# Kernel optimization log

Hardware: AMD Instinct MI355X
Metric: run time of the kernel (lower is better)

Reference implementation:

```python
import math
import jax, jax.numpy as jnp
from jax import lax

D_MODEL = 1024
BATCH = 2
SEQ = 8192
DEPTH = 4

GRID_W = 64
CTX_LEN = 256

N_ATTN_LAYERS = (DEPTH + 1) // 2
N_SSM_LAYERS = DEPTH // 2

ATTN_WIDTH = D_MODEL // 2
HEAD_DIM = 64
N_Q_HEADS = ATTN_WIDTH // HEAD_DIM
N_KV_HEADS = 2
Q_PER_KV = N_Q_HEADS // N_KV_HEADS
KV_WIDTH = N_KV_HEADS * HEAD_DIM
Q_BLOCK = 128
ROPE_THETA = 10000.0
GMLP_WIDTH = D_MODEL // 2
GMLP_CHUNK = 128
GMLP_GROUPS = 4
GMLP_GROUP_DIM = GMLP_WIDTH // GMLP_GROUPS
MIX_IN = ATTN_WIDTH + 2 * KV_WIDTH + 2 * GMLP_WIDTH
MIX_OUT = ATTN_WIDTH + GMLP_WIDTH
SSM_INNER = 2 * D_MODEL
SSM_HEAD_DIM = 64
SSM_HEADS = SSM_INNER // SSM_HEAD_DIM
SSM_GROUPS = 4
SSM_STATE = 128
SSM_CONV = 3
SSM_CHUNK = 128
SSM_BC_WIDTH = SSM_GROUPS * SSM_STATE
SSM_CONV_DIM = SSM_INNER + 2 * SSM_BC_WIDTH
SSM_IN = SSM_INNER + SSM_CONV_DIM + 2 * SSM_HEADS
FFN_HIDDEN = -(-8 * D_MODEL // (3 * 256)) * 256
NORM_EPS = 1e-6


def rms_norm(x, g):
    xf = x.astype(jnp.float32)
    y = xf * lax.rsqrt(jnp.mean(xf * xf, axis=-1, keepdims=True) + NORM_EPS)
    return (y * g.astype(jnp.float32)).astype(x.dtype)


def adaln(cond, w, b):
    return jnp.split(jax.nn.silu(cond) @ w + b, 6, axis=-1)


def modulate(h, shift, scale):
    return h * (1 + scale) + shift


def axial_rope_tables(rows):
    t = jnp.arange(rows * GRID_W)
    row = (t // GRID_W).astype(jnp.float32)
    col = (t % GRID_W).astype(jnp.float32)
    n_freq = HEAD_DIM // 4
    inv = ROPE_THETA ** (-jnp.arange(n_freq, dtype=jnp.float32) / n_freq)
    ang = jnp.concatenate([row[:, None] * inv, col[:, None] * inv], axis=-1)
    return jnp.cos(ang), jnp.sin(ang)


def apply_rope(x, cos, sin):
    half = HEAD_DIM // 2
    x1 = x[..., :half].astype(jnp.float32)
    x2 = x[..., half:].astype(jnp.float32)
    cs = cos[None, :, None, :]
    sn = sin[None, :, None, :]
    return jnp.concatenate([x1 * cs - x2 * sn, x2 * cs + x1 * sn], axis=-1).astype(x.dtype)


def gqa_attend(q, k, v):
    s = jnp.einsum("bqkgd,btkd->bkgqt", q, k).astype(jnp.float32) * (HEAD_DIM ** -0.5)
    p = jax.nn.softmax(s, axis=-1).astype(v.dtype)
    return jnp.einsum("bkgqt,btkd->bqkgd", p, v)


def latent_attention(q, k, v, k_ctx, v_ctx):
    b, s = q.shape[:2]
    k_all = jnp.concatenate([k_ctx, k], axis=1)
    v_all = jnp.concatenate([v_ctx, v], axis=1)
    qb = q.reshape(b, s // Q_BLOCK, Q_BLOCK, N_KV_HEADS, Q_PER_KV, HEAD_DIM).transpose(1, 0, 2, 3, 4, 5)
    o = lax.map(lambda qi: gqa_attend(qi, k_all, v_all), qb)
    return o.transpose(1, 0, 2, 3, 4, 5).reshape(b, s, ATTN_WIDTH)


def spatial_gating(u, v, norm_g, w_s, b_s):
    b, l, _ = u.shape
    vn = rms_norm(v.reshape(b, l, GMLP_GROUPS, GMLP_GROUP_DIM), norm_g.reshape(GMLP_GROUPS, GMLP_GROUP_DIM))
    vc = vn.reshape(b, l // GMLP_CHUNK, GMLP_CHUNK, GMLP_GROUPS, GMLP_GROUP_DIM)
    s = jnp.einsum("gpq,bnqgc->bnpgc", w_s, vc) + b_s.T[None, None, :, :, None]
    return u * s.reshape(b, l, GMLP_WIDTH)


def attn_gmlp_mixer(hx, hc, w_in, w_out, q_g, k_g, sgu_g, sgu_w, sgu_b, cos, sin):
    def project(h):
        b, l = h.shape[:2]
        p = h @ w_in
        q, k, v, gm = jnp.split(p, [ATTN_WIDTH, ATTN_WIDTH + KV_WIDTH, ATTN_WIDTH + 2 * KV_WIDTH], axis=-1)
        q = rms_norm(q.reshape(b, l, N_Q_HEADS, HEAD_DIM), q_g)
        k = rms_norm(k.reshape(b, l, N_KV_HEADS, HEAD_DIM), k_g)
        v = v.reshape(b, l, N_KV_HEADS, HEAD_DIM)
        gu, gv = jnp.split(jax.nn.gelu(gm), 2, axis=-1)
        return q, k, v, gu, gv

    b, l = hx.shape[:2]
    lc = hc.shape[1]
    qx, kx, vx, ux, gx = project(hx)
    qc, kc, vc, uc, gc = project(hc)
    qx = apply_rope(qx, cos, sin)
    kx = apply_rope(kx, cos, sin)
    att_x = latent_attention(qx.reshape(b, l, N_KV_HEADS, Q_PER_KV, HEAD_DIM), kx, vx, kc, vc)
    att_c = gqa_attend(qc.reshape(b, lc, N_KV_HEADS, Q_PER_KV, HEAD_DIM), kc, vc).reshape(b, lc, ATTN_WIDTH)
    sg_x = spatial_gating(ux, gx, sgu_g, sgu_w, sgu_b)
    sg_c = spatial_gating(uc, gc, sgu_g, sgu_w, sgu_b)
    out_x = jnp.concatenate([att_x, sg_x], axis=-1) @ w_out
    out_c = jnp.concatenate([att_c, sg_c], axis=-1) @ w_out
    return out_x, out_c


def depthwise_conv(x, w, b):
    k = w.shape[0]
    y = lax.conv_general_dilated(x, w[:, None, :].astype(x.dtype), window_strides=(1,),
                                 padding=[((k - 1) // 2, k // 2)],
                                 dimension_numbers=("NWC", "WIO", "NWC"),
                                 feature_group_count=x.shape[-1])
    return y + b


def ssd_scan(x, dt, a, bm, cm, h0):
    b, l, h, p = x.shape
    g, n = bm.shape[2], bm.shape[3]
    r = h // g
    nc = l // SSM_CHUNK
    L = SSM_CHUNK
    xd = (x * dt[..., None]).reshape(b, nc, L, g, r, p)
    da = (dt * a).reshape(b, nc, L, g, r).transpose(0, 3, 4, 1, 2)
    bc = bm.reshape(b, nc, L, g, n)
    cc = cm.reshape(b, nc, L, g, n)
    a_cs = jnp.cumsum(da, axis=-1)
    lower = jnp.tril(jnp.ones((L, L), dtype=bool))
    seg = jnp.where(lower, a_cs[..., :, None] - a_cs[..., None, :], -jnp.inf)
    decay_in = jnp.exp(seg)
    cb = jnp.einsum("bclgn,bcsgn->bgcls", cc, bc)
    y_diag = jnp.einsum("bgcls,bgrcls,bcsgrp->bclgrp", cb, decay_in, xd)
    decay_to_end = jnp.exp(a_cs[..., -1:] - a_cs)
    chunk_states = jnp.einsum("bcsgn,bgrcs,bcsgrp->cbgrpn", bc, decay_to_end, xd)
    chunk_decay = jnp.exp(a_cs[..., -1]).transpose(3, 0, 1, 2)

    def step(state, inp):
        s_c, dec = inp
        return state * dec[..., None, None] + s_c, state

    h_final, h_start = lax.scan(step, h0.reshape(b, g, r, p, n), (chunk_states, chunk_decay))
    y_off = jnp.einsum("bclgn,cbgrpn,bgrcl->bclgrp", cc, h_start, jnp.exp(a_cs))
    y = (y_diag + y_off).reshape(b, l, h, p)
    return y, h_final.reshape(b, h, p, n)


def maybe_flip(t, rev):
    return jnp.flip(t, axis=1) if rev else t


def ssd_mixer(hx, hc, w_in, conv_w, conv_b, dt_bias, a_log, d_skip, norm_g, w_out):
    a = -jnp.exp(a_log.astype(jnp.float32))

    def prep(h):
        b, l = h.shape[:2]
        p = h @ w_in
        z, xbc, dt = jnp.split(p, [SSM_INNER, SSM_INNER + SSM_CONV_DIM], axis=-1)
        xbc = jax.nn.silu(depthwise_conv(xbc, conv_w, conv_b))
        xs, bm, cm = jnp.split(xbc, [SSM_INNER, SSM_INNER + SSM_BC_WIDTH], axis=-1)
        xs = xs.reshape(b, l, SSM_HEADS, SSM_HEAD_DIM).astype(jnp.float32)
        bm = bm.reshape(b, l, SSM_GROUPS, SSM_STATE).astype(jnp.float32)
        cm = cm.reshape(b, l, SSM_GROUPS, SSM_STATE).astype(jnp.float32)
        dt = jax.nn.softplus(dt.astype(jnp.float32).reshape(b, l, 2, SSM_HEADS) + dt_bias.astype(jnp.float32))
        return z, xs, bm, cm, dt

    zx, xx, bx, cx, dtx = prep(hx)
    zc, xc, bc, cc, dtc = prep(hc)
    b = hx.shape[0]
    d = d_skip.astype(jnp.float32)[:, None]
    y_x = d * xx
    y_c = d * xc
    for direction in range(2):
        rev = direction == 1
        h0 = jnp.zeros((b, SSM_HEADS, SSM_HEAD_DIM, SSM_STATE), jnp.float32)
        yc_d, hc_d = ssd_scan(maybe_flip(xc, rev), maybe_flip(dtc[:, :, direction], rev), a[direction],
                              maybe_flip(bc, rev), maybe_flip(cc, rev), h0)
        yx_d, _ = ssd_scan(maybe_flip(xx, rev), maybe_flip(dtx[:, :, direction], rev), a[direction],
                           maybe_flip(bx, rev), maybe_flip(cx, rev), hc_d)
        y_c = y_c + maybe_flip(yc_d, rev)
        y_x = y_x + maybe_flip(yx_d, rev)

    def finish(y, z):
        b_, l_ = z.shape[:2]
        y = y.reshape(b_, l_, SSM_INNER) * jax.nn.silu(z.astype(jnp.float32))
        y = rms_norm(y.reshape(b_, l_, SSM_GROUPS, SSM_INNER // SSM_GROUPS),
                     norm_g.reshape(SSM_GROUPS, SSM_INNER // SSM_GROUPS)).reshape(b_, l_, SSM_INNER)
        return y.astype(z.dtype) @ w_out

    return finish(y_x, zx), finish(y_c, zc)


def swiglu(h, w_in, w_out):
    g, u = jnp.split(h @ w_in, 2, axis=-1)
    return (jax.nn.silu(g) * u) @ w_out


def setup_inputs(seed: int = 0) -> dict:
    key = jax.random.key(seed)
    ks = jax.random.split(key, 28)
    f32 = jnp.float32

    def nrm(k, shape, fan_in):
        return jax.random.normal(k, shape, f32) * fan_in ** -0.5

    def gain(k, shape):
        return 1.0 + 0.05 * jax.random.normal(k, shape, f32)

    dt0 = jnp.exp(jax.random.uniform(ks[22], (N_SSM_LAYERS, 2, SSM_HEADS), f32, math.log(1e-3), math.log(1e-1)))
    return {
        "x": jax.random.normal(ks[0], (BATCH, SEQ, D_MODEL), f32),
        "c": jax.random.normal(ks[1], (BATCH, D_MODEL), f32),
        "ctx": jax.random.normal(ks[2], (BATCH, CTX_LEN, D_MODEL), f32),
        "c_ctx": jax.random.normal(ks[3], (D_MODEL,), f32),
        "ada_w": nrm(ks[4], (DEPTH, D_MODEL, 6 * D_MODEL), D_MODEL),
        "ada_b": 0.02 * jax.random.normal(ks[5], (DEPTH, 6 * D_MODEL), f32),
        "norm1_g": gain(ks[6], (DEPTH, D_MODEL)),
        "norm2_g": gain(ks[7], (DEPTH, D_MODEL)),
        "ffn_w_in": nrm(ks[8], (DEPTH, D_MODEL, 2 * FFN_HIDDEN), D_MODEL),
        "ffn_w_out": nrm(ks[9], (DEPTH, FFN_HIDDEN, D_MODEL), FFN_HIDDEN),
        "mix_w_in": nrm(ks[10], (N_ATTN_LAYERS, D_MODEL, MIX_IN), D_MODEL),
        "mix_w_out": nrm(ks[11], (N_ATTN_LAYERS, MIX_OUT, D_MODEL), MIX_OUT),
        "q_norm_g": gain(ks[12], (N_ATTN_LAYERS, HEAD_DIM)),
        "k_norm_g": gain(ks[13], (N_ATTN_LAYERS, HEAD_DIM)),
        "sgu_norm_g": gain(ks[14], (N_ATTN_LAYERS, GMLP_WIDTH)),
        "sgu_w": nrm(ks[15], (N_ATTN_LAYERS, GMLP_GROUPS, GMLP_CHUNK, GMLP_CHUNK), GMLP_CHUNK),
        "sgu_b": gain(ks[16], (N_ATTN_LAYERS, GMLP_GROUPS, GMLP_CHUNK)),
        "ssm_w_in": nrm(ks[17], (N_SSM_LAYERS, D_MODEL, SSM_IN), D_MODEL),
        "ssm_conv_w": nrm(ks[18], (N_SSM_LAYERS, SSM_CONV, SSM_CONV_DIM), SSM_CONV),
        "ssm_conv_b": 0.02 * jax.random.normal(ks[19], (N_SSM_LAYERS, SSM_CONV_DIM), f32),
        "ssm_dt_bias": dt0 + jnp.log(-jnp.expm1(-dt0)),
        "ssm_a_log": jnp.log(jax.random.uniform(ks[20], (N_SSM_LAYERS, 2, SSM_HEADS), f32, 1.0, 16.0)),
        "ssm_d": gain(ks[21], (N_SSM_LAYERS, SSM_HEADS)),
        "ssm_norm_g": gain(ks[23], (N_SSM_LAYERS, SSM_INNER)),
        "ssm_w_out": nrm(ks[24], (N_SSM_LAYERS, SSM_INNER, D_MODEL), SSM_INNER),
    }


# ... rest of the reference not shown
```

## Files before the change

### kernel.hip

```cpp
#include <hip/hip_runtime.h>
#include <hip/hip_cooperative_groups.h>
#include <cstdio>
#include <cstdint>
namespace cg = cooperative_groups;

typedef unsigned short bf16_t;
typedef short bf16x8 __attribute__((ext_vector_type(8)));
typedef short bf16x4 __attribute__((ext_vector_type(4)));
typedef float f32x4 __attribute__((ext_vector_type(4)));
typedef unsigned u32x4 __attribute__((ext_vector_type(4)));
typedef unsigned u32x2 __attribute__((ext_vector_type(2)));

constexpr int D = 1024, NB = 2, SEQ = 8192, CTX = 256;
constexpr int ML = NB * SEQ;
constexpr int MC = NB * CTX;
constexpr int MT = ML + MC;
constexpr int TALL = CTX + SEQ;
constexpr int FFH = 2816;
constexpr int MIXIN = 1792;
constexpr int SSMIN = 5184, SSMIN_PAD = 5248;
constexpr int SSI = 2048;
constexpr float EPS = 1e-6f;

constexpr size_t MB = 1024 * 1024;
constexpr size_t WS_MOD = 0;
constexpr size_t WS_ROPE = 1 * MB;
constexpr size_t WS_XCTX = 3 * MB;
constexpr size_t WS_SGW = 5 * MB + 512 * 1024;
constexpr size_t WS_BAR = 7 * MB;
constexpr size_t WS_WT = 8 * MB;
constexpr size_t WT_FFNIN = 0;
constexpr size_t WT_FFNOUT = WT_FFNIN + (size_t)5632 * 1024 * 2;
constexpr size_t WT_MIXIN = WT_FFNOUT + (size_t)1024 * 2816 * 2;
constexpr size_t WT_MIXOUT = WT_MIXIN + (size_t)SSMIN_PAD * 1024 * 2;
constexpr size_t WT_END = WT_MIXOUT + (size_t)1024 * 2048 * 2;
constexpr size_t WS_R0 = WS_WT + ((WT_END + MB - 1) / MB) * MB;
constexpr size_t SZ_XBC = (size_t)MT * 3072 * 2;
constexpr size_t SZ_HN = (size_t)MT * 1024 * 2;
constexpr size_t WS_XBC = WS_R0;
constexpr size_t WS_HN = WS_XBC + SZ_XBC;
constexpr size_t WS_YF = WS_XBC;
constexpr size_t WS_YB = WS_YF + (size_t)MT * 2048 * 2;
constexpr size_t WS_R1 = WS_HN + SZ_HN;
constexpr size_t WS_Z = WS_R1;
constexpr size_t WS_XT = WS_Z + (size_t)MT * 2048 * 2;
constexpr size_t WS_BN = WS_XT + (size_t)MT * 2048 * 2;
constexpr size_t WS_CN = WS_BN + (size_t)MT * 512 * 2;
constexpr size_t WS_BT = WS_CN + (size_t)MT * 512 * 2;
constexpr size_t WS_DT = WS_BT + (size_t)MT * 512 * 2;
constexpr size_t WS_END_ODD = WS_DT + (size_t)MT * 64 * 4;
constexpr size_t WS_Q = WS_R1;
constexpr size_t WS_K = WS_Q + (size_t)MT * 512 * 2;
constexpr size_t WS_VT = WS_K + (size_t)MT * 128 * 2;
constexpr size_t WS_U = WS_VT + (size_t)MT * 128 * 2;
constexpr size_t WS_GVT = WS_U + (size_t)MT * 512 * 2;
// ... 252 lines not shown
        const float* gsrc = (tn < 4 ? p.q_norm_g : p.k_norm_g) + j2 * 64;
        const float* cosT = (const float*)(p.ws + WS_ROPE);
        const float* sinT = cosT + 8192 * 32;
#pragma unroll
        for (int i = 0; i < MI; ++i) {
            const int row = m0 + wave * 16 * MI + i * 16 + l16;
#pragma unroll
            for (int hh = 0; hh < 2; ++hh) {
                float ss = 0.f;
#pragma unroll
                for (int j = 0; j < 4; ++j) { const f32x4 v = acc[i][hh * 4 + j]; ss += v[0] * v[0] + v[1] * v[1] + v[2] * v[2] + v[3] * v[3]; }
                ss += __shfl_xor(ss, 16); ss += __shfl_xor(ss, 32);
                const float rstd = rsqrtf(ss * (1.f / 64.f) + EPS);
                f32x4 y[4];
#pragma unroll
                for (int j = 0; j < 4; ++j) {
                    const f32x4 gv = *(const f32x4*)(gsrc + j * 16 + quad * 4);
                    y[j] = acc[i][hh * 4 + j] * rstd * gv;
                }
                if (row < ML) {
                    const int s = row & (SEQ - 1);
#pragma unroll
                    for (int j = 0; j < 2; ++j) {
                        const f32x4 cs = *(const f32x4*)(cosT + (size_t)s * 32 + j * 16 + quad * 4);
                        const f32x4 sn = *(const f32x4*)(sinT + (size_t)s * 32 + j * 16 + quad * 4);
                        const f32x4 x1 = y[j], x2 = y[j + 2];
                        y[j] = x1 * cs - x2 * sn;
                        y[j + 2] = x2 * cs + x1 * sn;
                    }
                }
                if (tn < 4) {
                    bf16_t* q = (bf16_t*)(p.ws + WS_Q) + (size_t)row * 512 + (tn * 2 + hh) * 64;
#pragma unroll
                    for (int j = 0; j < 4; ++j) st4bf(q + j * 16 + quad * 4, y[j][0] * 0.125f, y[j][1] * 0.125f, y[j][2] * 0.125f, y[j][3] * 0.125f);
                } else {
                    const int b = row < ML ? (row >> 13) : ((row - ML) >> 8);
                    const int t = row < ML ? CTX + (row & (SEQ - 1)) : ((row - ML) & (CTX - 1));
                    bf16_t* k = (bf16_t*)(p.ws + WS_K) + ((size_t)b * TALL + t) * 128 + hh * 64;
#pragma unroll
                    for (int j = 0; j < 4; ++j) st4bf(k + j * 16 + quad * 4, y[j][0], y[j][1], y[j][2], y[j][3]);
                }
            }
        }
    } else if (tn == 5) {
        bf16_t* vt = (bf16_t*)(p.ws + WS_VT);
#pragma unroll
        for (int i = 0; i < MI; ++i) {
            const int row = m0 + wave * 16 * MI + i * 16 + l16;
            const int b = row < ML ? (row >> 13) : ((row - ML) >> 8);
            const int t = row < ML ? CTX + (row & (SEQ - 1)) : ((row - ML) & (CTX - 1));
#pragma unroll
            for (int j = 0; j < 8; ++j) {
                const int kh = j >> 2;
#pragma unroll
                for (int r = 0; r < 4; ++r) {
                    const int d = (j & 3) * 16 + quad * 4 + r;
                    vt[((size_t)(b * 2 + kh) * 64 + d) * TALL + t] = f2bf(acc[i][j][r]);
                }
            }
        }
    } else if (tn < 10) {
        bf16_t* u = (bf16_t*)(p.ws + WS_U);
#pragma unroll
        for (int i = 0; i < MI; ++i) {
            const int row = m0 + wave * 16 * MI + i * 16 + l16;
#pragma unroll
            for (int j = 0; j < 8; ++j) {
// ... 9 lines not shown
        for (int i = 0; i < MI; ++i) {
            const int row = m0 + wave * 16 * MI + i * 16 + l16;
            float ss = 0.f;
#pragma unroll
            for (int j = 0; j < 8; ++j) {
                f32x4 v = acc[i][j];
                v[0] = geluf(v[0]); v[1] = geluf(v[1]); v[2] = geluf(v[2]); v[3] = geluf(v[3]);
                acc[i][j] = v;
                ss += v[0] * v[0] + v[1] * v[1] + v[2] * v[2] + v[3] * v[3];
            }
            ss += __shfl_xor(ss, 16); ss += __shfl_xor(ss, 32);
            const float rstd = rsqrtf(ss * (1.f / 128.f) + EPS);
            const int chunk = row >> 7, pt = row & 127;
#pragma unroll
            for (int j = 0; j < 8; ++j) {
                const f32x4 gv = *(const f32x4*)(gn + j * 16 + quad * 4);
#pragma unroll
                for (int r = 0; r < 4; ++r) {
                    const int cc = g * 128 + j * 16 + quad * 4 + r;
                    gvt[((size_t)chunk * 512 + cc) * 128 + pt] = f2bf(acc[i][j][r] * rstd * gv[r]);
                }
            }
        }
    }
}

template <int MI>
__device__ __forceinline__ void epi_ssmin(CParams& p, int j2, int m0, int tn, const f32x4 (&acc)[MI][8]) {
    const int lane = tid_() & 63, wave = tid_() >> 6, l16 = lane & 15, quad = lane >> 4;
#pragma unroll
    for (int i = 0; i < MI; ++i) {
        const int row = m0 + wave * 16 * MI + i * 16 + l16;
        if (tn < 16) {
            bf16_t* z = (bf16_t*)(p.ws + WS_Z) + (size_t)row * 2048 + tn * 128;
#pragma unroll
            for (int j = 0; j < 8; ++j) { const f32x4 v = acc[i][j]; st4bf(z + j * 16 + quad * 4, siluf(v[0]), siluf(v[1]), siluf(v[2]), siluf(v[3])); }
        } else if (tn < 40) {
            bf16_t* xb = (bf16_t*)(p.ws + WS_XBC) + (size_t)row * 3072 + (tn - 16) * 128;
#pragma unroll
            for (int j = 0; j < 8; ++j) { const f32x4 v = acc[i][j]; st4bf(xb + j * 16 + quad * 4, v[0], v[1], v[2], v[3]); }
        } else {
            float* dt = (float*)(p.ws + WS_DT) + (size_t)row * 64;
            const float* bias = p.ssm_dt_bias + j2 * 64;
#pragma unroll
            for (int j = 0; j < 4; ++j) {
                const int c = j * 16 + quad * 4;
                const f32x4 v = acc[i][j];
                f32x4 o;
                o[0] = softplusf(v[0] + bias[c + 0]); o[1] = softplusf(v[1] + bias[c + 1]);
                o[2] = softplusf(v[2] + bias[c + 2]); o[3] = softplusf(v[3] + bias[c + 3]);
                *(f32x4*)(dt + c) = o;
            }
        }
    }
}

enum { G_MIXIN = 0, G_MIXOUT, G_SSMIN, G_SSMOUT, G_FFNIN, G_FFNOUT };

template <int KIND>
__device__ void gemm_phase(CParams& p, int layer, bf16_t* smem) {
    const int j2 = layer >> 1;
    constexpr int lda = (KIND == G_SSMOUT) ? 2048 : (KIND == G_FFNOUT) ? FFH : 1024;
    constexpr int K = lda, ldw = K;
    constexpr int N = (KIND == G_MIXIN) ? MIXIN : (KIND == G_SSMIN) ? SSMIN_PAD : (KIND == G_FFNIN) ? 2 * FFH : 1024;
    constexpr size_t aoff = (KIND == G_MIXOUT) ? WS_AS : (KIND == G_SSMOUT) ? WS_YF : (KIND == G_FFNOUT) ? WS_HID : WS_HN;
    constexpr size_t woff = (KIND == G_MIXIN || KIND == G_SSMIN) ? WT_MIXIN : (KIND == G_MIXOUT || KIND == G_SSMOUT) ? WT_MIXOUT : (KIND == G_FFNIN) ? WT_FFNIN : WT_FFNOUT;
    const bf16_t* A = (const bf16_t*)(p.ws + aoff);
    const bf16_t* W = (const bf16_t*)(p.ws + WS_WT + woff);
    constexpr int MI = (KIND == G_MIXIN) ? 2 : 4;
    constexpr int FRAG = (KIND == G_SSMOUT) ? 0 : 1;
    constexpr int nN = N >> 7, nM = MT / (64 * MI);
    const float* mod = (const float*)(p.ws + WS_MOD) + (size_t)layer * 3 * 6144;
    bf16_t* sW = smem;
    if (N == 1024) {
        const int nlat = (ML / 256) * 8, nctx = layer == 3 ? 0 : (MC / 64) * 8;
        const float* gate = mod + (KIND == G_FFNOUT ? 5 : 2) * 1024;
        for (int t = blockIdx.x; t < nlat + nctx; t += gridDim.x) {
            if (t < nlat) {
                const int u = (gridDim.x == 512) ? ((t & 7) * 64 + (t >> 3)) : t;
                const int tm = u >> 3, tn = u & 7;
                f32x4 acc[4][8];
                gemm_tile<4, lda, ldw, K, FRAG>(A + (size_t)tm * 256 * lda, W + (size_t)tn * 128 * ldw, acc, sW);
                epi_resid<4>(p, tm * 256, tn * 128, acc, gate);
            } else {
                const int u = t - nlat, tm = u >> 3, tn = u & 7;
                f32x4 acc[1][8];
                gemm_tile<1, lda, ldw, K, FRAG>(A + (size_t)(ML + tm * 64) * lda, W + (size_t)tn * 128 * ldw, acc, sW);
                epi_resid<1>(p, ML + tm * 64, tn * 128, acc, gate);
            }
        }
        return;
    }
    constexpr int T = nM * nN, share = (T + 7) / 8, nsc = (nN + 7) / 8;
    const int xcd = blockIdx.x & 7, slot = blockIdx.x >> 3, nslot = gridDim.x >> 3;
    for (int li = slot; li < share; li += nslot) {
        const int u = xcd * share + li;
        if (u >= T) break;
        int sc = u / (nM * 8); if (sc > nsc - 1) sc = nsc - 1;
        const int rem = u - sc * nM * 8, wd = (sc == nsc - 1) ? (nN - 8 * sc) : 8;
        const int tm = rem / wd, tn = sc * 8 + rem - tm * wd;
        f32x4 acc[MI][8];
        gemm_tile<MI, lda, ldw, K, FRAG>(A + (size_t)tm * (64 * MI) * lda, W + (size_t)tn * 128 * ldw, acc, sW);
        if (KIND == G_MIXIN) epi_mixin<MI>(p, j2, tm * (64 * MI), tn, acc);
// ... 131 lines not shown
            if (tid < 192) {
                const int sgi = tid >> 6;
                const float v = red[(0 * 3 + sgi) * 64 + cl] + red[(1 * 3 + sgi) * 64 + cl] + red[(2 * 3 + sgi) * 64 + cl] + red[(3 * 3 + sgi) * 64 + cl];
                const int n = cb * 64 + cl;
                mod[((size_t)layer * 3 + sgi) * 6144 + n] = v + p.ada_b[layer * 6144 + n];
            }
        }
        lds_sync();
    }
    convert_layer_weights(p, 0, smf);
}

__device__ __forceinline__ void attn_item(CParams& p, int j2, int b, int h, int q0row, int nkeys, bf16_t* smem) {
    const int tid = tid_(), lane = tid & 63, wave = tid >> 6, l16 = lane & 15, quad = lane >> 4;
    const int kh = h >> 2;
    const bf16_t* Q = (const bf16_t*)(p.ws + WS_Q);
    const bf16_t* Kb = (const bf16_t*)(p.ws + WS_K) + (size_t)b * TALL * 128 + kh * 64;
    const bf16_t* Vb = (const bf16_t*)(p.ws + WS_VT) + (size_t)(b * 2 + kh) * 64 * TALL;
    bf16_t* sK = smem; bf16_t* sV = smem + 64 * GST;
    constexpr float LOG2E = 1.4426950408889634f;
    float mb;
    {
        float gq = fabsf(p.q_norm_g[j2 * 64 + lane]), gk = fabsf(p.k_norm_g[j2 * 64 + lane]);
#pragma unroll
        for (int o = 1; o < 64; o <<= 1) { gq = fmaxf(gq, __shfl_xor(gq, o)); gk = fmaxf(gk, __shfl_xor(gk, o)); }
        mb = 8.f * 1.02f * gq * gk * LOG2E;
    }
    bf16x8 qf[4][2];
#pragma unroll
    for (int i = 0; i < 4; ++i)
#pragma unroll
        for (int ks = 0; ks < 2; ++ks)
            qf[i][ks] = *(const bf16x8*)(Q + (size_t)(q0row + wave * 64 + i * 16 + l16) * 512 + h * 64 + ks * 32 + quad * 8);
    f32x4 o[4][4];
#pragma unroll
    for (int d = 0; d < 4; ++d)
#pragma unroll
        for (int i = 0; i < 4; ++i) o[d][i] = (f32x4){0.f, 0.f, 0.f, 0.f};
    float lrun[4] = {0.f, 0.f, 0.f, 0.f};
    const int srow = tid >> 3, skc = (tid & 7) * 8;
    u32x4 rk[2], rv[2];
#pragma unroll
    for (int i = 0; i < 2; ++i) {
        rk[i] = *(const u32x4*)(Kb + (size_t)(srow + i * 32) * 128 + skc);
        rv[i] = *(const u32x4*)(Vb + (size_t)(srow + i * 32) * TALL + skc);
    }
    const int nt = nkeys >> 6;
#pragma unroll 1
    for (int kt = 0; kt < nt; ++kt) {
        lds_sync();
#pragma unroll
        for (int i = 0; i < 2; ++i) {
            *(u32x4*)(sK + (srow + i * 32) * GST + skc) = rk[i];
            *(u32x4*)(sV + (srow + i * 32) * GST + skc) = rv[i];
        }
        lds_sync();
        {
            const int t0 = (kt + 1 < nt ? kt + 1 : kt) << 6;
#pragma unroll
            for (int i = 0; i < 2; ++i) {
                rk[i] = *(const u32x4*)(Kb + (size_t)(t0 + srow + i * 32) * 128 + skc);
                rv[i] = *(const u32x4*)(Vb + (size_t)(srow + i * 32) * TALL + t0 + skc);
            }
        }
        bf16x8 pf[2][4];
#pragma unroll
        for (int ih = 0; ih < 2; ++ih) {
            f32x4 s[4][2];
#pragma unroll
            for (int tt = 0; tt < 4; ++tt)
#pragma unroll
                for (int i = 0; i < 2; ++i) s[tt][i] = (f32x4){0.f, 0.f, 0.f, 0.f};
#pragma unroll
            for (int ks = 0; ks < 2; ++ks)
#pragma unroll
                for (int tt = 0; tt < 4; ++tt) {
                    const bf16x8 kf = lds16(sK + (tt * 16 + l16) * GST + ks * 32 + quad * 8);
#pragma unroll
                    for (int i = 0; i < 2; ++i) s[tt][i] = mfma16(kf, qf[ih * 2 + i][ks], s[tt][i]);
                }
#pragma unroll
            for (int i = 0; i < 2; ++i) {
                float ls = 0.f;
#pragma unroll
                for (int tt = 0; tt < 4; ++tt) {
#pragma unroll
                    for (int r = 0; r < 4; ++r) { const float e = __builtin_amdgcn_exp2f(s[tt][i][r] * LOG2E - mb); s[tt][i][r] = e; ls += e; }
                }
                lrun[ih * 2 + i] += ls;
#pragma unroll
                for (int ksp = 0; ksp < 2; ++ksp) pf[ksp][ih * 2 + i] = pack8(s[2 * ksp][i], s[2 * ksp + 1][i]);
            }
        }
#pragma unroll
        for (int ksp = 0; ksp < 2; ++ksp)
#pragma unroll
            for (int d = 0; d < 4; ++d) {
                const bf16_t* vp = sV + (d * 16 + l16) * GST + ksp * 32 + quad * 4;
                const bf16x8 vf = lds8x2(vp, vp + 16);
#pragma unroll
                for (int i = 0; i < 4; ++i) o[d][i] = mfma16(vf, pf[ksp][i], o[d][i]);
            }
    }
    bf16_t* as = (bf16_t*)(p.ws + WS_AS);
#pragma unroll
    for (int i = 0; i < 4; ++i) {
        float l = lrun[i];
        l += __shfl_xor(l, 16); l += __shfl_xor(l, 32);
        const float inv = 1.f / l;
        const int row = q0row + wave * 64 + i * 16 + l16;
#pragma unroll
        for (int d = 0; d < 4; ++d)
            st4bf(as + frag_off(row, h * 64 + d * 16 + quad * 4, 1024), o[d][i][0] * inv, o[d][i][1] * inv, o[d][i][2] * inv, o[d][i][3] * inv);
    }
}

__device__ void sg_item(CParams& p, int j2, int chunk, int g, bf16_t* smem) {
    const int lane = tid_() & 63, wave = tid_() >> 6, l16 = lane & 15, quad = lane >> 4;
    const bf16_t* A = (const bf16_t*)(p.ws + WS_SGW) + (size_t)(j2 * 4 + g) * 128 * 128;
    const bf16_t* W = (const bf16_t*)(p.ws + WS_GVT) + ((size_t)chunk * 512 + g * 128) * 128;
    f32x4 acc[2][8];
    gemm_tile<2, 128, 128, 128>(A, W, acc, smem);
    const bf16_t* u = (const bf16_t*)(p.ws + WS_U);
    bf16_t* as = (bf16_t*)(p.ws + WS_AS);
    const float* bs = p.sgu_b + (size_t)(j2 * 4 + g) * 128;
#pragma unroll
    for (int i = 0; i < 2; ++i) {
        const int pt = wave * 32 + i * 16 + l16;
        const int row = chunk * 128 + pt;
        const float bias = bs[pt];
#pragma unroll
        for (int j = 0; j < 8; ++j) {
            const int c = g * 128 + j * 16 + quad * 4;
            const u32x2 uw = *(const u32x2*)(u + (size_t)row * 512 + c);
            const float u0 = __uint_as_float(uw.x << 16), u1 = __uint_as_float(uw.x & 0xffff0000u);
            const float u2 = __uint_as_float(uw.y << 16), u3 = __uint_as_float(uw.y & 0xffff0000u);
            const f32x4 v = acc[i][j];
            st4bf(as + frag_off(row, 512 + c, 1024), u0 * (v[0] + bias), u1 * (v[1] + bias), u2 * (v[2] + bias), u3 * (v[3] + bias));
        }
    }
}
// ... 155 lines not shown
            }
        bf16x8 mf[2];
#pragma unroll
        for (int i = 0; i < 2; ++i) {
            const int l = wave * 32 + i * 16 + l16;
#pragma unroll
            for (int s2 = 0; s2 < 2; ++s2)
#pragma unroll
                for (int r = 0; r < 4; ++r) {
                    const int s = sp * 32 + s2 * 16 + quad * 4 + r;
                    const float arg = s < l ? (pfl[i] - sPf[s]) : (rbl[i] - sRb[s]);
                    float coef = __expf(fminf(arg, 0.f)) * (s < l ? sdtf[s] : sdtb[s]);
                    if (s == l) coef = sdtf[s] + sdtb[s];
                    gt[s2][i][r] *= coef;
                }
            mf[i] = pack8(gt[0][i], gt[1][i]);
        }
#pragma unroll
        for (int pt = 0; pt < 4; ++pt) {
            const bf16_t* xp = sX + (pt * 16 + l16) * SST + sp * 32 + quad * 4;
            const bf16x8 xf = lds8x2(xp, xp + 16);
#pragma unroll
            for (int i = 0; i < 2; ++i) y[pt][i] = mfma16(xf, mf[i], y[pt][i]);
        }
    }
#pragma unroll
    for (int i = 0; i < 2; ++i) {
        const int l = wave * 32 + i * 16 + l16;
#pragma unroll
        for (int pt = 0; pt < 4; ++pt) {
            f32x4 v = y[pt][i];
#pragma unroll
            for (int r = 0; r < 4; ++r) v[r] += dsk * bf2f(sX[(pt * 16 + quad * 4 + r) * SST + l]);
            st4bf(Y + (size_t)(row0 + l) * 2048 + h * 64 + pt * 16 + quad * 4, v[0], v[1], v[2], v[3]);
        }
    }
}

__device__ void ssd_diag_phase(CParams& p, int layer, bf16_t* smem) {
    const int j2 = layer >> 1;
    for (int t = blockIdx.x; t < (MT / 128) * 32; t += gridDim.x) {
        const int h = t & 31, chunk = t >> 5;
        ssd_diag_item(p, j2, chunk * 128, h, smem);
    }
}

struct SsdPre { u32x4 xq; u32x4 bt[2][4]; u32x4 cf[2][4]; u32x2 yold[2]; float dt0, dt1; };

__device__ __forceinline__ int ssd_row0(int b, int dir, int cc) {
    if (cc < 2) { const int ci = dir ? 1 - cc : cc; return ML + b * CTX + ci * 128; }
    const int k = cc - 2; const int ci = dir ? 63 - k : k; return b * SEQ + ci * 128;
}

__device__ __forceinline__ void ssd_scan_item(CParams& p, int j2, int b, int dir, int h, int pq, bf16_t* smem) {
    const int tid = tid_(), lane = tid & 63, wave = tid >> 6, l16 = lane & 15, quad = lane >> 4;
    const int g = h >> 3;
    bf16_t* sX = smem;
    bf16_t* sH = sX + 16 * SST;
    float* seacs = (float*)(sH + 16 * SST);
    float* sw = seacs + 128;
    float* sdec = sw + 128;
    const bf16_t* XT = (const bf16_t*)(p.ws + WS_XT) + (size_t)(h * 64 + pq * 16 + (tid >> 4)) * MT + (tid & 15) * 8;
    const bf16_t* Cn = (const bf16_t*)(p.ws + WS_CN) + ((size_t)(wave * 2) * 16 + g * 4) * 512 + lane * 8;
    const bf16_t* BT = (const bf16_t*)(p.ws + WS_BT) + (size_t)(g * 8 + wave * 2) * (MT / 32) * 512 + lane * 8;
    const float* DT = (const float*)(p.ws + WS_DT) + dir * 32 + h;
    bf16_t* Y = (bf16_t*)(p.ws + (dir ? WS_YB : WS_YF)) + (size_t)(wave * 32 + l16) * 2048 + h * 64 + pq * 16 + quad * 4;
    const float a = -expf(p.ssm_a_log[(j2 * 2 + dir) * 32 + h]);
    f32x4 st[2];
    st[0] = (f32x4){0.f, 0.f, 0.f, 0.f}; st[1] = (f32x4){0.f, 0.f, 0.f, 0.f};
    SsdPre S0, S1;
    auto load_small = [&](SsdPre& S, int r) __attribute__((always_inline)) {
        S.xq = *(const u32x4*)(XT + r);
        S.dt0 = DT[(size_t)(r + lane) * 64]; S.dt1 = DT[(size_t)(r + 64 + lane) * 64];
    };
    auto load_cf = [&](SsdPre& S, int r) __attribute__((always_inline)) {
#pragma unroll
        for (int i = 0; i < 2; ++i)
#pragma unroll
            for (int ks = 0; ks < 4; ++ks) S.cf[i][ks] = *(const u32x4*)(Cn + ((size_t)((r >> 4) + i) * 16 + ks) * 512);
    };
    auto load_yold = [&](SsdPre& S, int r) __attribute__((always_inline)) {
#pragma unroll
        for (int i = 0; i < 2; ++i) S.yold[i] = dir == 0 ? *(const u32x2*)(Y + (size_t)(r + i * 16) * 2048) : (u32x2){0u, 0u};
    };
    auto load_bt = [&](SsdPre& S, int r) __attribute__((always_inline)) {
#pragma unroll
        for (int nt = 0; nt < 2; ++nt)
#pragma unroll
            for (int ks = 0; ks < 4; ++ks) S.bt[nt][ks] = *(const u32x4*)(BT + ((size_t)nt * (MT / 32) + (r >> 5) + ks) * 512);
    };
    {
        const int r0 = ssd_row0(b, dir, 0), r1 = ssd_row0(b, dir, 1);
        load_small(S0, r0); load_cf(S0, r0); load_yold(S0, r0); load_bt(S0, r0);
        load_small(S1, r1); load_cf(S1, r1); load_yold(S1, r1); load_bt(S1, r1);
    }
    auto body = [&](SsdPre& S, int cc) __attribute__((always_inline)) {
        const int row0 = ssd_row0(b, dir, cc);
        const int row2 = ssd_row0(b, dir, cc + 2 < 66 ? cc + 2 : 65);
        lds_sync();
        *(u32x4*)(sX + (tid >> 4) * SST + (tid & 15) * 8) = S.xq;
#pragma unroll
        for (int nt = 0; nt < 2; ++nt) st4bf(sH + l16 * SST + wave * 32 + nt * 16 + quad * 4, st[nt][0], st[nt][1], st[nt][2], st[nt][3]);
        if (wave < 2) {
            const f32x2 sc2 = scan128(S.dt0 * a, S.dt1 * a, lane, dir);
            const float total = dir == 0 ? __shfl(sc2.y, 63) : __shfl(sc2.x, 0);
            if (wave == 0) { seacs[lane] = __expf(sc2.x); sw[lane] = S.dt0 * __expf(total - sc2.x); if (lane == 0) sdec[0] = __expf(total); }
            else { seacs[64 + lane] = __expf(sc2.y); sw[64 + lane] = S.dt1 * __expf(total - sc2.y); }
        }
        lds_sync();
        load_small(S, row2);
        f32x4 yo[2];
        yo[0] = (f32x4){0.f, 0.f, 0.f, 0.f}; yo[1] = (f32x4){0.f, 0.f, 0.f, 0.f};
#pragma unroll
        for (int ks = 0; ks < 4; ++ks) {
            const bf16x8 hf = lds16(sH + l16 * SST + ks * 32 + quad * 8);
#pragma unroll
            for (int i = 0; i < 2; ++i) yo[i] = mfma16(hf, __builtin_bit_cast(bf16x8, S.cf[i][ks]), yo[i]);
        }
        __builtin_amdgcn_sched_barrier(0);
        load_cf(S, row2);
#pragma unroll
        for (int i = 0; i < 2; ++i) {
            const float e = seacs[wave * 32 + i * 16 + l16];
            const float o0 = __uint_as_float(S.yold[i].x << 16), o1 = __uint_as_float(S.yold[i].x & 0xffff0000u);
            const float o2 = __uint_as_float(S.yold[i].y << 16), o3 = __uint_as_float(S.yold[i].y & 0xffff0000u);
            st4bf(Y + (size_t)(row0 + i * 16) * 2048, yo[i][0] * e + o0, yo[i][1] * e + o1, yo[i][2] * e + o2, yo[i][3] * e + o3);
        }
        __builtin_amdgcn_sched_barrier(0);
        load_yold(S, row2);
        {
            const float dec = sdec[0];
            st[0] *= dec; st[1] *= dec;
#pragma unroll
            for (int ks = 0; ks < 4; ++ks) {
                const f32x4 w0 = *(const f32x4*)(sw + ks * 32 + quad * 8), w1 = *(const f32x4*)(sw + ks * 32 + quad * 8 + 4);
                const u32x4 raw = *(const u32x4*)(sX + l16 * SST + ks * 32 + quad * 8);
                u32x4 xs;
                xs.x = pack2(__uint_as_float(raw.x << 16) * w0[0], __uint_as_float(raw.x & 0xffff0000u) * w0[1]);
                xs.y = pack2(__uint_as_float(raw.y << 16) * w0[2], __uint_as_float(raw.y & 0xffff0000u) * w0[3]);
                xs.z = pack2(__uint_as_float(raw.z << 16) * w1[0], __uint_as_float(raw.z & 0xffff0000u) * w1[1]);
                xs.w = pack2(__uint_as_float(raw.w << 16) * w1[2], __uint_as_float(raw.w & 0xffff0000u) * w1[3]);
                const bf16x8 xbf = __builtin_bit_cast(bf16x8, xs);
#pragma unroll
                for (int nt = 0; nt < 2; ++nt) st[nt] = mfma16(__builtin_bit_cast(bf16x8, S.bt[nt][ks]), xbf, st[nt]);
            }
        }
        __builtin_amdgcn_sched_barrier(0);
        load_bt(S, row2);
    };
#pragma unroll 1
    for (int cc = 0; cc < 66; cc += 2) {
        body(S0, cc);
        body(S1, cc + 1);
    }
}

__device__ void ssd_scan_phase(CParams& p, int layer, bf16_t* smem) {
    const int j2 = layer >> 1;
    for (int t = blockIdx.x; t < NB * 2 * 32 * 4; t += gridDim.x) {
        const int xcd = t & 7, li = t >> 3, gi = xcd * 2 + (li >> 5);
        const int pq = li & 3, h = (gi & 3) * 8 + ((li & 31) >> 2), dir = (gi >> 2) & 1, b = gi >> 3;
        ssd_scan_item(p, j2, b, dir, h, pq, smem);
    }
}

__device__ void finish_phase(CParams& p, int layer) {
    const int j2 = layer >> 1, lane = tid_() & 63, wave = tid_() >> 6;
    bf16_t* yf = (bf16_t*)(p.ws + WS_YF); const bf16_t* yb = (const bf16_t*)(p.ws + WS_YB); const bf16_t* z = (const bf16_t*)(p.ws + WS_Z);
    const float* gn = p.ssm_norm_g + (size_t)j2 * 2048;
    for (int row = blockIdx.x * 4 + wave; row < MT; row += gridDim.x * 4) {
#pragma unroll
        for (int g = 0; g < 4; ++g) {
            const size_t off = (size_t)row * 2048 + g * 512 + lane * 8;
            const u32x4 a = *(const u32x4*)(yf + off), bq = *(const u32x4*)(yb + off), zq = *(const u32x4*)(z + off);
            const unsigned aw[4] = {a.x, a.y, a.z, a.w}, bw[4] = {bq.x, bq.y, bq.z, bq.w}, zw[4] = {zq.x, zq.y, zq.z, zq.w};
            float v[8]; float ss = 0.f;
#pragma unroll
            for (int k = 0; k < 4; ++k) {
                v[2 * k] = (__uint_as_float(aw[k] << 16) + __uint_as_float(bw[k] << 16)) * __uint_as_float(zw[k] << 16);
                v[2 * k + 1] = (__uint_as_float(aw[k] & 0xffff0000u) + __uint_as_float(bw[k] & 0xffff0000u)) * __uint_as_float(zw[k] & 0xffff0000u);
                ss += v[2 * k] * v[2 * k] + v[2 * k + 1] * v[2 * k + 1];
            }
#pragma unroll
            for (int o = 1; o < 64; o <<= 1) ss += __shfl_xor(ss, o);
            const float rstd = rsqrtf(ss * (1.f / 512.f) + EPS);
            const f32x4 g0 = *(const f32x4*)(gn + g * 512 + lane * 8), g1 = *(const f32x4*)(gn + g * 512 + lane * 8 + 4);
            u32x4 o4;
            o4.x = pack2(v[0] * rstd * g0[0], v[1] * rstd * g0[1]); o4.y = pack2(v[2] * rstd * g0[2], v[3] * rstd * g0[3]);
            o4.z = pack2(v[4] * rstd * g1[0], v[5] * rstd * g1[1]); o4.w = pack2(v[6] * rstd * g1[2], v[7] * rstd * g1[3]);
            *(u32x4*)(yf + off) = o4;
        }
    }
}

__global__ void __launch_bounds__(256, 2) hybrid_fwd(Params p) {
    extern __shared__ __attribute__((aligned(16))) unsigned char lds[];
    cg::grid_group grid = cg::this_grid();
    bf16_t* smem = (bf16_t*)lds; float* smf = (float*)lds;
    volatile LAS unsigned* bst = (volatile LAS unsigned*)(lds + LDS_BYTES - 16);
    if (threadIdx.x == 0) { bst[0] = 0u; bst[1] = 0u; }
    __syncthreads();
    const XcdBarrier xb = xcd_barrier_post((unsigned*)(p.ws + WS_BAR), bst);
    enum { C_NORM1 = 0, C_MIXIN, C_ATTN, C_MIXOUT, C_NORM2, C_FFNIN, C_FFNOUT, C_SSMIN, C_CONV, C_SSD, C_FINISH, C_SSMOUT, C_PRO, C_SSDB };
    const unsigned long long evc = 0x6543210ull;
    const unsigned long long odc = 0x654BAD9870ull;
    for (int ph = 0; ph < 35; ++ph) {
        int code, layer;
        if (ph == 0) { code = C_PRO; layer = 0; }
        else {
            const int q = ph - 1, pair = q / 17, r = q - pair * 17;
            if (r < 7) { layer = 2 * pair; code = (int)((evc >> (4 * r)) & 15); }
            else { layer = 2 * pair + 1; code = (int)((odc >> (4 * (r - 7))) & 15); }
        }
        CParams* kp = (CParams*)__builtin_amdgcn_kernarg_segment_ptr();
        asm volatile("" : "+s"(kp));
        CParams& q = *kp;
#define PHASE(c) asm volatile("" : "+s"(code)); if (code == (c))
        PHASE(C_PRO) prologue(q, smf);
        PHASE(C_NORM1) { if (layer > 0) convert_layer_weights(q, layer, smf); norm_phase(q, layer, 0); }
        PHASE(C_NORM2) norm_phase(q, layer, 1);
        PHASE(C_MIXIN) gemm_phase<G_MIXIN>(q, layer, smem);
        PHASE(C_ATTN) attn_sg_phase(q, layer, smem);
        PHASE(C_MIXOUT) gemm_phase<G_MIXOUT>(q, layer, smem);
// ... 37 lines not shown
```

Measured before the change: 4.967 ms.

## Store SSM outputs in MFMA fragment layout and fold softmax denominator into PV MFMA

The SSD scan, skip-path output and SiLU gate z are now written in the fragment-tiled layout that the GEMM A-loader expects. The out-projection can then use the fragment GEMM path, and the finish (gated RMSNorm) phase is rewritten to walk 16-row fragment tiles with a two-pass read. Separately, attention folds log2(e) into the Q scale and starts scores at -max, so each score needs only one exp2 with no multiply or subtract. The per-row softmax sum now comes from an extra MFMA against a row of ones appended to the V tile, replacing the running VALU sums. The trade-off is that the finish phase reads its inputs twice, and attention spends an extra fifth MFMA column block.

After: 4.826 ms. 2.9% less time.

```diff
diff --git a/kernel.hip b/kernel.hip
--- a/kernel.hip
+++ b/kernel.hip
@@ -21,6 +21,7 @@
 constexpr int SSMIN = 5184, SSMIN_PAD = 5248;
 constexpr int SSI = 2048;
 constexpr float EPS = 1e-6f;
+constexpr float QSCALE = 0.125f * 1.4426950408889634f;
 
 constexpr size_t MB = 1024 * 1024;
 constexpr size_t WS_MOD = 0;
@@ -339,7 +340,7 @@
                 if (tn < 4) {
                     bf16_t* q = (bf16_t*)(p.ws + WS_Q) + (size_t)row * 512 + (tn * 2 + hh) * 64;
 #pragma unroll
-                    for (int j = 0; j < 4; ++j) st4bf(q + j * 16 + quad * 4, y[j][0] * 0.125f, y[j][1] * 0.125f, y[j][2] * 0.125f, y[j][3] * 0.125f);
+                    for (int j = 0; j < 4; ++j) st4bf(q + j * 16 + quad * 4, y[j][0] * QSCALE, y[j][1] * QSCALE, y[j][2] * QSCALE, y[j][3] * QSCALE);
                 } else {
                     const int b = row < ML ? (row >> 13) : ((row - ML) >> 8);
                     const int t = row < ML ? CTX + (row & (SEQ - 1)) : ((row - ML) & (CTX - 1));
@@ -415,9 +416,9 @@
     for (int i = 0; i < MI; ++i) {
         const int row = m0 + wave * 16 * MI + i * 16 + l16;
         if (tn < 16) {
-            bf16_t* z = (bf16_t*)(p.ws + WS_Z) + (size_t)row * 2048 + tn * 128;
-#pragma unroll
-            for (int j = 0; j < 8; ++j) { const f32x4 v = acc[i][j]; st4bf(z + j * 16 + quad * 4, siluf(v[0]), siluf(v[1]), siluf(v[2]), siluf(v[3])); }
+            bf16_t* z = (bf16_t*)(p.ws + WS_Z);
+#pragma unroll
+            for (int j = 0; j < 8; ++j) { const f32x4 v = acc[i][j]; st4bf(z + frag_off(row, tn * 128 + j * 16 + quad * 4, 2048), siluf(v[0]), siluf(v[1]), siluf(v[2]), siluf(v[3])); }
         } else if (tn < 40) {
             bf16_t* xb = (bf16_t*)(p.ws + WS_XBC) + (size_t)row * 3072 + (tn - 16) * 128;
 #pragma unroll
@@ -451,7 +452,7 @@
     const bf16_t* A = (const bf16_t*)(p.ws + aoff);
     const bf16_t* W = (const bf16_t*)(p.ws + WS_WT + woff);
     constexpr int MI = (KIND == G_MIXIN) ? 2 : 4;
-    constexpr int FRAG = (KIND == G_SSMOUT) ? 0 : 1;
+    constexpr int FRAG = 1;
     constexpr int nN = N >> 7, nM = MT / (64 * MI);
     const float* mod = (const float*)(p.ws + WS_MOD) + (size_t)layer * 3 * 6144;
     bf16_t* sW = smem;
@@ -649,12 +650,17 @@
 #pragma unroll
         for (int ks = 0; ks < 2; ++ks)
             qf[i][ks] = *(const bf16x8*)(Q + (size_t)(q0row + wave * 64 + i * 16 + l16) * 512 + h * 64 + ks * 32 + quad * 8);
-    f32x4 o[4][4];
-#pragma unroll
-    for (int d = 0; d < 4; ++d)
+    f32x4 o[5][4];
+#pragma unroll
+    for (int d = 0; d < 5; ++d)
 #pragma unroll
         for (int i = 0; i < 4; ++i) o[d][i] = (f32x4){0.f, 0.f, 0.f, 0.f};
-    float lrun[4] = {0.f, 0.f, 0.f, 0.f};
+    lds_sync();
+    {
+        const int r = 64 + (tid >> 4);
+        u32x2 one; one.x = r == 64 ? 0x3F803F80u : 0u; one.y = one.x;
+        *(u32x2*)(sV + r * GST + (tid & 15) * 4) = one;
+    }
     const int srow = tid >> 3, skc = (tid & 7) * 8;
     u32x4 rk[2], rv[2];
 #pragma unroll
@@ -687,7 +693,7 @@
 #pragma unroll
             for (int tt = 0; tt < 4; ++tt)
 #pragma unroll
-                for (int i = 0; i < 2; ++i) s[tt][i] = (f32x4){0.f, 0.f, 0.f, 0.f};
+                for (int i = 0; i < 2; ++i) s[tt][i] = (f32x4){-mb, -mb, -mb, -mb};
 #pragma unroll
             for (int ks = 0; ks < 2; ++ks)
 #pragma unroll
@@ -698,13 +704,11 @@
                 }
 #pragma unroll
             for (int i = 0; i < 2; ++i) {
-                float ls = 0.f;
 #pragma unroll
                 for (int tt = 0; tt < 4; ++tt) {
 #pragma unroll
-                    for (int r = 0; r < 4; ++r) { const float e = __builtin_amdgcn_exp2f(s[tt][i][r] * LOG2E - mb); s[tt][i][r] = e; ls += e; }
+                    for (int r = 0; r < 4; ++r) s[tt][i][r] = __builtin_amdgcn_exp2f(s[tt][i][r]);
                 }
-                lrun[ih * 2 + i] += ls;
 #pragma unroll
                 for (int ksp = 0; ksp < 2; ++ksp) pf[ksp][ih * 2 + i] = pack8(s[2 * ksp][i], s[2 * ksp + 1][i]);
             }
@@ -712,7 +716,7 @@
 #pragma unroll
         for (int ksp = 0; ksp < 2; ++ksp)
 #pragma unroll
-            for (int d = 0; d < 4; ++d) {
+            for (int d = 0; d < 5; ++d) {
                 const bf16_t* vp = sV + (d * 16 + l16) * GST + ksp * 32 + quad * 4;
                 const bf16x8 vf = lds8x2(vp, vp + 16);
 #pragma unroll
@@ -722,8 +726,7 @@
     bf16_t* as = (bf16_t*)(p.ws + WS_AS);
 #pragma unroll
     for (int i = 0; i < 4; ++i) {
-        float l = lrun[i];
-        l += __shfl_xor(l, 16); l += __shfl_xor(l, 32);
+        const float l = __shfl(o[4][i][0], l16);
         const float inv = 1.f / l;
         const int row = q0row + wave * 64 + i * 16 + l16;
 #pragma unroll
@@ -945,7 +948,7 @@
             f32x4 v = y[pt][i];
 #pragma unroll
             for (int r = 0; r < 4; ++r) v[r] += dsk * bf2f(sX[(pt * 16 + quad * 4 + r) * SST + l]);
-            st4bf(Y + (size_t)(row0 + l) * 2048 + h * 64 + pt * 16 + quad * 4, v[0], v[1], v[2], v[3]);
+            st4bf(Y + frag_off(row0 + l, h * 64 + pt * 16 + quad * 4, 2048), v[0], v[1], v[2], v[3]);
         }
     }
 }
@@ -977,7 +980,7 @@
     const bf16_t* Cn = (const bf16_t*)(p.ws + WS_CN) + ((size_t)(wave * 2) * 16 + g * 4) * 512 + lane * 8;
     const bf16_t* BT = (const bf16_t*)(p.ws + WS_BT) + (size_t)(g * 8 + wave * 2) * (MT / 32) * 512 + lane * 8;
     const float* DT = (const float*)(p.ws + WS_DT) + dir * 32 + h;
-    bf16_t* Y = (bf16_t*)(p.ws + (dir ? WS_YB : WS_YF)) + (size_t)(wave * 32 + l16) * 2048 + h * 64 + pq * 16 + quad * 4;
+    bf16_t* Y = (bf16_t*)(p.ws + (dir ? WS_YB : WS_YF)) + frag_off(wave * 32 + l16, h * 64 + pq * 16 + quad * 4, 2048);
     const float a = -expf(p.ssm_a_log[(j2 * 2 + dir) * 32 + h]);
     f32x4 st[2];
     st[0] = (f32x4){0.f, 0.f, 0.f, 0.f}; st[1] = (f32x4){0.f, 0.f, 0.f, 0.f};
@@ -994,7 +997,7 @@
     };
     auto load_yold = [&](SsdPre& S, int r) __attribute__((always_inline)) {
 #pragma unroll
-        for (int i = 0; i < 2; ++i) S.yold[i] = dir == 0 ? *(const u32x2*)(Y + (size_t)(r + i * 16) * 2048) : (u32x2){0u, 0u};
+        for (int i = 0; i < 2; ++i) S.yold[i] = dir == 0 ? *(const u32x2*)(Y + (size_t)((r >> 4) + i) * (64 * 512)) : (u32x2){0u, 0u};
     };
     auto load_bt = [&](SsdPre& S, int r) __attribute__((always_inline)) {
 #pragma unroll
@@ -1037,7 +1040,7 @@
             const float e = seacs[wave * 32 + i * 16 + l16];
             const float o0 = __uint_as_float(S.yold[i].x << 16), o1 = __uint_as_float(S.yold[i].x & 0xffff0000u);
             const float o2 = __uint_as_float(S.yold[i].y << 16), o3 = __uint_as_float(S.yold[i].y & 0xffff0000u);
-            st4bf(Y + (size_t)(row0 + i * 16) * 2048, yo[i][0] * e + o0, yo[i][1] * e + o1, yo[i][2] * e + o2, yo[i][3] * e + o3);
+            st4bf(Y + (size_t)((row0 >> 4) + i) * (64 * 512), yo[i][0] * e + o0, yo[i][1] * e + o1, yo[i][2] * e + o2, yo[i][3] * e + o3);
         }
         __builtin_amdgcn_sched_barrier(0);
         load_yold(S, row2);
@@ -1078,30 +1081,46 @@
 }
 
 __device__ void finish_phase(CParams& p, int layer) {
-    const int j2 = layer >> 1, lane = tid_() & 63, wave = tid_() >> 6;
+    const int j2 = layer >> 1, lane = tid_() & 63, wave = tid_() >> 6, quad = lane >> 4;
     bf16_t* yf = (bf16_t*)(p.ws + WS_YF); const bf16_t* yb = (const bf16_t*)(p.ws + WS_YB); const bf16_t* z = (const bf16_t*)(p.ws + WS_Z);
     const float* gn = p.ssm_norm_g + (size_t)j2 * 2048;
-    for (int row = blockIdx.x * 4 + wave; row < MT; row += gridDim.x * 4) {
-#pragma unroll
+    for (int tr = blockIdx.x * 4 + wave; tr < MT / 16; tr += gridDim.x * 4) {
+        const size_t base = (size_t)tr * 64 * 512 + lane * 8;
+#pragma unroll 1
         for (int g = 0; g < 4; ++g) {
-            const size_t off = (size_t)row * 2048 + g * 512 + lane * 8;
-            const u32x4 a = *(const u32x4*)(yf + off), bq = *(const u32x4*)(yb + off), zq = *(const u32x4*)(z + off);
-            const unsigned aw[4] = {a.x, a.y, a.z, a.w}, bw[4] = {bq.x, bq.y, bq.z, bq.w}, zw[4] = {zq.x, zq.y, zq.z, zq.w};
-            float v[8]; float ss = 0.f;
-#pragma unroll
-            for (int k = 0; k < 4; ++k) {
-                v[2 * k] = (__uint_as_float(aw[k] << 16) + __uint_as_float(bw[k] << 16)) * __uint_as_float(zw[k] << 16);
-                v[2 * k + 1] = (__uint_as_float(aw[k] & 0xffff0000u) + __uint_as_float(bw[k] & 0xffff0000u)) * __uint_as_float(zw[k] & 0xffff0000u);
-                ss += v[2 * k] * v[2 * k] + v[2 * k + 1] * v[2 * k + 1];
-            }
-#pragma unroll
-            for (int o = 1; o < 64; o <<= 1) ss += __shfl_xor(ss, o);
+            float ss = 0.f;
+#pragma unroll 4
+            for (int kk = 0; kk < 16; ++kk) {
+                const size_t off = base + (size_t)(g * 16 + kk) * 512;
+                const u32x4 a = *(const u32x4*)(yf + off), bq = *(const u32x4*)(yb + off), zq = *(const u32x4*)(z + off);
+                const unsigned aw[4] = {a.x, a.y, a.z, a.w}, bw[4] = {bq.x, bq.y, bq.z, bq.w}, zw[4] = {zq.x, zq.y, zq.z, zq.w};
+#pragma unroll
+                for (int k = 0; k < 4; ++k) {
+                    const float v0 = (__uint_as_float(aw[k] << 16) + __uint_as_float(bw[k] << 16)) * __uint_as_float(zw[k] << 16);
+                    const float v1 = (__uint_as_float(aw[k] & 0xffff0000u) + __uint_as_float(bw[k] & 0xffff0000u)) * __uint_as_float(zw[k] & 0xffff0000u);
+                    ss += v0 * v0 + v1 * v1;
+                }
+            }
+            ss += __shfl_xor(ss, 16); ss += __shfl_xor(ss, 32);
             const float rstd = rsqrtf(ss * (1.f / 512.f) + EPS);
-            const f32x4 g0 = *(const f32x4*)(gn + g * 512 + lane * 8), g1 = *(const f32x4*)(gn + g * 512 + lane * 8 + 4);
-            u32x4 o4;
-            o4.x = pack2(v[0] * rstd * g0[0], v[1] * rstd * g0[1]); o4.y = pack2(v[2] * rstd * g0[2], v[3] * rstd * g0[3]);
-            o4.z = pack2(v[4] * rstd * g1[0], v[5] * rstd * g1[1]); o4.w = pack2(v[6] * rstd * g1[2], v[7] * rstd * g1[3]);
-            *(u32x4*)(yf + off) = o4;
+#pragma unroll 4
+            for (int kk = 0; kk < 16; ++kk) {
+                const size_t off = base + (size_t)(g * 16 + kk) * 512;
+                const u32x4 a = *(const u32x4*)(yf + off), bq = *(const u32x4*)(yb + off), zq = *(const u32x4*)(z + off);
+                const unsigned aw[4] = {a.x, a.y, a.z, a.w}, bw[4] = {bq.x, bq.y, bq.z, bq.w}, zw[4] = {zq.x, zq.y, zq.z, zq.w};
+                const int col = (g * 16 + kk) * 32 + quad * 8;
+                const f32x4 g0 = *(const f32x4*)(gn + col), g1 = *(const f32x4*)(gn + col + 4);
+                const float gg[8] = {g0[0], g0[1], g0[2], g0[3], g1[0], g1[1], g1[2], g1[3]};
+                unsigned ow[4];
+#pragma unroll
+                for (int k = 0; k < 4; ++k) {
+                    const float v0 = (__uint_as_float(aw[k] << 16) + __uint_as_float(bw[k] << 16)) * __uint_as_float(zw[k] << 16);
+                    const float v1 = (__uint_as_float(aw[k] & 0xffff0000u) + __uint_as_float(bw[k] & 0xffff0000u)) * __uint_as_float(zw[k] & 0xffff0000u);
+                    ow[k] = pack2(v0 * rstd * gg[2 * k], v1 * rstd * gg[2 * k + 1]);
+                }
+                u32x4 o4; o4.x = ow[0]; o4.y = ow[1]; o4.z = ow[2]; o4.w = ow[3];
+                *(u32x4*)(yf + off) = o4;
+            }
         }
     }
 }
```
